# Kernel optimization log

Measured on AMD Instinct MI355X. Metric: run time of the kernel, lower is better.

The kernel has to match this reference:

```python
import math
import jax, jax.numpy as jnp
from jax import lax
import numpy as np

D_MODEL = 1024
BATCH = 4
SEQ = 4096
DEPTH = 4

GRID_W = 64
CTX_LEN = 256
HEAD_DIM = 64
A_HEADS = 4
A_KV_HEADS = 2
B_HEADS = 4
B_QK_DIM = HEAD_DIM // 2
C_HEADS = 4
NA_KH = 8
NA_KW = 16
S5_GROUPS = 16
S5_GROUP_CH = 16
S5_STATE = 64
S5_DT_MIN = 1e-3
S5_DT_MAX = 1e-1

A_WIDTH = A_HEADS * HEAD_DIM
A_KV_WIDTH = A_KV_HEADS * HEAD_DIM
B_WIDTH = B_HEADS * HEAD_DIM
C_WIDTH = C_HEADS * HEAD_DIM
S5_WIDTH = S5_GROUPS * S5_GROUP_CH
MIX_WIDTH = A_WIDTH + B_WIDTH + C_WIDTH + S5_WIDTH
IN_SIZES = (A_WIDTH, A_KV_WIDTH, A_KV_WIDTH, A_WIDTH,
            B_WIDTH, B_WIDTH, B_WIDTH, B_WIDTH,
            C_WIDTH, C_WIDTH, C_WIDTH, C_WIDTH,
            S5_WIDTH, S5_WIDTH)
IN_WIDTH = sum(IN_SIZES)
IN_SPLITS = tuple(int(s) for s in np.cumsum(IN_SIZES)[:-1])

Q_BLOCK = 128
ROPE_BASE = 10000.0
RMS_EPS = 1e-6
LN_EPS = 1e-5
DEEPNORM_ALPHA = (2 * DEPTH) ** 0.25
DEEPNORM_BETA = (8 * DEPTH) ** -0.25


def rms_norm(x, g):
    xf = x.astype(jnp.float32)
    y = xf * lax.rsqrt(jnp.mean(xf * xf, axis=-1, keepdims=True) + RMS_EPS)
    return (y * g).astype(x.dtype)


def layer_norm(x, g, b):
    xf = x.astype(jnp.float32)
    mu = jnp.mean(xf, axis=-1, keepdims=True)
    var = jnp.mean(jnp.square(xf - mu), axis=-1, keepdims=True)
    return ((xf - mu) * lax.rsqrt(var + LN_EPS) * g + b).astype(x.dtype)


def softmax32(s):
    return jax.nn.softmax(s.astype(jnp.float32), axis=-1)


def rope_1d(x, pos):
    half = x.shape[-1] // 2
    inv = ROPE_BASE ** (-jnp.arange(half, dtype=jnp.float32) / half)
    ang = pos.astype(jnp.float32)[:, None] * inv
    cos, sin = jnp.cos(ang).astype(x.dtype), jnp.sin(ang).astype(x.dtype)
    x1, x2 = x[..., :half], x[..., half:]
    return jnp.concatenate([x1 * cos - x2 * sin, x1 * sin + x2 * cos], axis=-1)


def rope_2d(x, row, col):
    h = x.shape[-1] // 2
    return jnp.concatenate([rope_1d(x[..., :h], row), rope_1d(x[..., h:], col)], axis=-1)


def split_heads(t, n):
    b, s, _ = t.shape
    return t.reshape(b, s, n, -1).transpose(0, 2, 1, 3)


def merge_heads(t):
    b, n, s, d = t.shape
    return t.transpose(0, 2, 1, 3).reshape(b, s, n * d)


def sweep_query_blocks(fn, qs):
    def to_blocks(q):
        qb = q.reshape(q.shape[:-2] + (q.shape[-2] // Q_BLOCK, Q_BLOCK, q.shape[-1]))
        return jnp.moveaxis(qb, -3, 0)
    out = lax.map(fn, tuple(to_blocks(q) for q in qs))
    out = jnp.moveaxis(out, 0, -3)
    return out.reshape(out.shape[:-3] + (-1, out.shape[-1]))


def attend(q, k, v, scale):
    p = softmax32(jnp.einsum('bkrqd,bktd->bkrqt', q, k) * scale).astype(v.dtype)
    return jnp.einsum('bkrqt,bktd->bkrqd', p, v)


def gqa_mixer(q_l, k_l, v_l, q_c, k_c, v_c, qn_g, kn_g, row, col, need_ctx):
    rep = A_HEADS // A_KV_HEADS
    scale = HEAD_DIM ** -0.5
    q = rope_2d(rms_norm(split_heads(q_l, A_HEADS), qn_g), row, col)
    k = rope_2d(rms_norm(split_heads(k_l, A_KV_HEADS), kn_g), row, col)
    v = split_heads(v_l, A_KV_HEADS)
    kc = rms_norm(split_heads(k_c, A_KV_HEADS), kn_g)
    vc = split_heads(v_c, A_KV_HEADS)
    k_all = jnp.concatenate([k, kc], axis=2)
    v_all = jnp.concatenate([v, vc], axis=2)

    def group(t):
        b, _, s, d = t.shape
        return t.reshape(b, A_KV_HEADS, rep, s, d)

    def ungroup(o):
        return o.reshape(o.shape[0], A_HEADS, o.shape[3], o.shape[4])

    o = sweep_query_blocks(lambda qs: attend(qs[0], k_all, v_all, scale), (group(q),))
    y_lat = merge_heads(ungroup(o))
    y_ctx = None
    if need_ctx:
        qc = group(rms_norm(split_heads(q_c, A_HEADS), qn_g))
        y_ctx = merge_heads(ungroup(attend(qc, kc, vc, scale)))
    return y_lat, y_ctx


def diff_attend(q1, q2, k1, k2, v, lam, scale):
    p1 = softmax32(jnp.einsum('bhqd,bhtd->bhqt', q1, k1) * scale)
    p2 = softmax32(jnp.einsum('bhqd,bhtd->bhqt', q2, k2) * scale)
    return jnp.einsum('bhqt,bhtd->bhqd', (p1 - lam * p2).astype(v.dtype), v)


def diff_mixer(q_l, k_l, v_l, q_c, k_c, v_c, lq1, lk1, lq2, lk2, subln_g, lam_init, row, col, need_ctx):
    scale = B_QK_DIM ** -0.5
    f32 = jnp.float32
    q = split_heads(q_l, B_HEADS)
    k = split_heads(k_l, B_HEADS)
    v = split_heads(v_l, B_HEADS)
    q1, q2 = rope_2d(q[..., :B_QK_DIM], row, col), rope_2d(q[..., B_QK_DIM:], row, col)
    k1, k2 = rope_2d(k[..., :B_QK_DIM], row, col), rope_2d(k[..., B_QK_DIM:], row, col)
    qc = split_heads(q_c, B_HEADS)
    kc = split_heads(k_c, B_HEADS)
    vc = split_heads(v_c, B_HEADS)
    kc1, kc2 = kc[..., :B_QK_DIM], kc[..., B_QK_DIM:]
    k1_all = jnp.concatenate([k1, kc1], axis=2)
    k2_all = jnp.concatenate([k2, kc2], axis=2)
    v_all = jnp.concatenate([v, vc], axis=2)
    lam = (jnp.exp(jnp.sum(lq1.astype(f32) * lk1.astype(f32)))
           - jnp.exp(jnp.sum(lq2.astype(f32) * lk2.astype(f32))) + lam_init)

    def post(o):
        return merge_heads(rms_norm(o, subln_g) * (1.0 - lam_init))

    o = sweep_query_blocks(
        lambda qs: diff_attend(qs[0], qs[1], k1_all, k2_all, v_all, lam, scale), (q1, q2))
    y_lat = post(o)
    y_ctx = None
    if need_ctx:
        y_ctx = post(diff_attend(qc[..., :B_QK_DIM], qc[..., B_QK_DIM:], kc1, kc2, vc, lam, scale))
    return y_lat, y_ctx


def na_mixer(q_l, k_l, v_l, q_c, k_c, v_c, rpb, need_ctx):
    bsz, seq, _ = q_l.shape
    rows = seq // GRID_W
    kh = min(NA_KH, rows)
    scale = HEAD_DIM ** -0.5
    q = split_heads(q_l, C_HEADS)
    k = split_heads(k_l, C_HEADS)
    v = split_heads(v_l, C_HEADS)
    kc = split_heads(k_c, C_HEADS)
    vc = split_heads(v_c, C_HEADS)

    def grid(t):
        return t.reshape(t.shape[0], t.shape[1], rows, GRID_W, t.shape[-1])

    qg, kg, vg = grid(q), grid(k), grid(v)
    wcol = jnp.arange(GRID_W)
    col_start = jnp.clip(wcol - NA_KW // 2, 0, GRID_W - NA_KW)
    col_idx = col_start[:, None] + jnp.arange(NA_KW)[None, :]
    dc_idx = col_idx - wcol[:, None] + (NA_KW - 1)

    def row_fn(args):
        r, q_row = args
        rs = jnp.clip(r - kh // 2, 0, rows - kh)
        k_win = lax.dynamic_slice_in_dim(kg, rs, kh, axis=2)[:, :, :, col_idx]
        v_win = lax.dynamic_slice_in_dim(vg, rs, kh, axis=2)[:, :, :, col_idx]
        dr_idx = rs + jnp.arange(kh) - r + (NA_KH - 1)
        bias = rpb[:, dr_idx[None, :, None], dc_idx[:, None, :]]
        s_win = jnp.einsum('bhwd,bhiwjd->bhwij', q_row, k_win) * scale + bias
        s_ctx = jnp.einsum('bhwd,bhtd->bhwt', q_row, kc) * scale
        b_, h_, w_ = s_win.shape[:3]
        p = softmax32(jnp.concatenate([s_win.reshape(b_, h_, w_, kh * NA_KW), s_ctx], axis=-1)).astype(v.dtype)
        p_win = p[..., :kh * NA_KW].reshape(b_, h_, w_, kh, NA_KW)
        p_ctx = p[..., kh * NA_KW:]
        return (jnp.einsum('bhwij,bhiwjd->bhwd', p_win, v_win)
                + jnp.einsum('bhwt,bhtd->bhwd', p_ctx, vc))

    out = lax.map(row_fn, (jnp.arange(rows), jnp.moveaxis(qg, 2, 0)))
    out = jnp.moveaxis(out, 0, 2).reshape(q.shape)
    y_lat = merge_heads(out)
    y_ctx = None
    if need_ctx:
        y_ctx = merge_heads(attend(split_heads(q_c, C_HEADS)[:, :, None], kc, vc, scale)[:, :, 0])
    return y_lat, y_ctx


def s5_discretise(a_re, a_im, log_dt, b_re, b_im):
    f32 = jnp.float32
    lam = lax.complex(a_re.astype(f32), a_im.astype(f32))
    dt = jnp.exp(log_dt.astype(f32))[:, None]
    lam_bar = jnp.exp(lam * dt)
    b = lax.complex(b_re.astype(f32), b_im.astype(f32))
    b_bar = ((lam_bar - 1.0) / lam)[..., None] * b
    return lam_bar, b_bar


def _ssm_combine(e1, e2):
    a1, b1 = e1
    a2, b2 = e2
    return a1 * a2, a2 * b1 + b2


def s5_scan(u, lam_bar, b_bar, h0, reverse):
    bu = jnp.einsum('gpc,blgc->blgp', b_bar, u.astype(jnp.complex64))
    if reverse:
        bu = jnp.flip(bu, axis=1)
    if h0 is not None:
        bu = bu.at[:, 0].add(lam_bar * h0)
    a = jnp.broadcast_to(lam_bar, bu.shape)
    _, h = lax.associative_scan(_ssm_combine, (a, bu), axis=1)
    h_last = h[:, -1]
    if reverse:
        h = jnp.flip(h, axis=1)
    return h, h_last


def s5_mixer(u_l, u_c, a_re, a_im, log_dt, b_re, b_im, c_re, c_im, d_skip, w_glu, need_ctx):
    f32 = jnp.float32

    def to_groups(u):
        return u.reshape(u.shape[0], u.shape[1], S5_GROUPS, S5_GROUP_CH)

    ug, ucg = to_groups(u_l), to_groups(u_c)
    disc_f = s5_discretise(a_re[0], a_im[0], log_dt[0], b_re[0], b_im[0])
    disc_b = s5_discretise(a_re[1], a_im[1], log_dt[1], b_re[1], b_im[1])
    c_f = lax.complex(c_re[0].astype(f32), c_im[0].astype(f32))
    c_b = lax.complex(c_re[1].astype(f32), c_im[1].astype(f32))

    def readout(h_f, h_b, u):
        y = (jnp.einsum('gcp,blgp->blgc', c_f, h_f).real
             + jnp.einsum('gcp,blgp->blgc', c_b, h_b).real)
        y = y.reshape(u.shape).astype(u.dtype) + d_skip * u
        z = jax.nn.gelu(y) @ w_glu
        z_val, z_gate = jnp.split(z, 2, axis=-1)
        return z_val * jax.nn.sigmoid(z_gate)

    hc_f, hf_last = s5_scan(ucg, disc_f[0], disc_f[1], None, False)
    hc_b, hb_last = s5_scan(ucg, disc_b[0], disc_b[1], None, True)
    hl_f, _ = s5_scan(ug, disc_f[0], disc_f[1], hf_last, False)
    hl_b, _ = s5_scan(ug, disc_b[0], disc_b[1], hb_last, True)
    y_lat = readout(hl_f, hl_b, u_l)
    y_ctx = readout(hc_f, hc_b, u_c) if need_ctx else None
    return y_lat, y_ctx

# ... rest of the reference not shown
```

## Files before the change

kernel.hip:

```cpp
#include <hip/hip_runtime.h>
#include <hip/hip_cooperative_groups.h>
#include <cstdint>
#include <cstdio>
#include <math.h>
namespace cg = cooperative_groups;

constexpr int D = 1024, NB = 4, S = 4096, NL = 4, GW = 64, CT = 256;
constexpr int T = S + CT;
constexpr int MT = NB * T;
constexpr int NP = 3328;
constexpr int AQ = 0, AK = 256, AV = 384, AG = 512, BQ = 768, BK = 1024, BV = 1280, BG = 1536, CQ = 1792, CK = 2048, CV = 2304, CG = 2560, DU = 2816, DG = 3072;
constexpr float RMS_EPS = 1e-6f, LN_EPS = 1e-5f;
constexpr float ALPHA = 1.681792830507429f;
constexpr float LOG2E = 1.4426950408889634f;
constexpr float C2A = 0.125f * LOG2E;
constexpr float C2B = 0.17677669529663687f * LOG2E;
constexpr int NCH = T / 64;
constexpr int NWAVES = 8, NTHR = 512;

typedef unsigned short bf16_t;
typedef float f32x4 __attribute__((ext_vector_type(4)));
typedef unsigned u32x4 __attribute__((ext_vector_type(4)));
typedef unsigned u32x2 __attribute__((ext_vector_type(2)));
#define LAS __attribute__((address_space(3)))
__device__ __forceinline__ float bf2f(bf16_t v) { return __uint_as_float(((unsigned)v) << 16); }
__device__ __forceinline__ unsigned f2bf_u(float f) { unsigned u = __float_as_uint(f); return (u + 0x7fffu + ((u >> 16) & 1u)) >> 16; }
__device__ __forceinline__ bf16_t f2bf(float f) { return (bf16_t)f2bf_u(f); }
__device__ __forceinline__ unsigned pk2(float lo, float hi) { return f2bf_u(lo) | (f2bf_u(hi) << 16); }
__device__ __forceinline__ float silu_f(float v) { return v / (1.f + __expf(-v)); }
__device__ __forceinline__ float sigm_f(float v) { return 1.f / (1.f + __expf(-v)); }
__device__ __forceinline__ float gelu_tanh(float v) { return 0.5f * v * (1.f + tanhf(0.7978845608028654f * (v + 0.044715f * v * v * v))); }

__device__ __forceinline__ int opaque_v(int x) { asm volatile("" : "+v"(x)); return x; }
__device__ __forceinline__ int opaque_s(int x) { asm volatile("" : "+s"(x)); return x; }
struct Params {
    const float *x, *c, *ctx, *c_ctx, *w_ada, *b_ada, *w_in, *w_out, *ln_g, *ln_b, *qn_g, *kn_g, *lq1, *lk1, *lq2, *lk2, *subln_g, *rpb;
    const float *a_re, *a_im, *log_dt, *b_re, *b_im, *c_re, *c_im, *s5_d, *w_glu;
    float* xl;
    float* xc;
    float* mod;
    float* tabA;
    float* tabB;
    bf16_t* Win_t;
    bf16_t* Wout_t;
    bf16_t* Wglu_t;
    bf16_t* A;
    bf16_t* P;
    bf16_t* ys5;
    float* Sbuf;
    bf16_t* Hinb;
    bf16_t* Ttab; bf16_t* Etab; bf16_t* Ftab; float* apow; float* lampow;
    unsigned* ctl;
    float* disc;
};
struct KArgs { const float* in[27]; float* out; unsigned char* ws; };
constexpr size_t al256(size_t x) { return (x + 255) & ~(size_t)255; }
constexpr size_t O_CTL = 0, O_XC = O_CTL + (1 << 20), O_MOD = O_XC + al256((size_t)NB * CT * D * 4), O_TABA = O_MOD + al256((size_t)NL * 5 * 3 * D * 4), O_TABB = O_TABA + 8192,
    O_WIN = O_TABB + 4096, O_WOUT = O_WIN + al256((size_t)NL * NP * D * 2), O_WGLU = O_WOUT + al256((size_t)NL * D * D * 2), O_A = O_WGLU + al256((size_t)NL * 512 * 256 * 2),
    O_P = O_A + al256((size_t)MT * D * 2), O_YS5 = O_P + al256((size_t)MT * NP * 2), O_SBUF = O_YS5 + al256((size_t)MT * 256 * 2), O_HINB = O_SBUF + al256((size_t)NB * 16 * 272 * 256 * 4), O_TTAB = O_HINB + al256((size_t)NB * 16 * 272 * 256 * 2),
    O_ETAB = O_TTAB + al256((size_t)NL * 16 * 31 * 256 * 2), O_FTAB = O_ETAB + al256((size_t)NL * 16 * 2 * 128 * 256 * 2), O_LAM16 = O_FTAB + al256((size_t)NL * 16 * 2 * 256 * 128 * 2),
    O_LAMPOW = O_LAM16 + al256((size_t)NL * 2 * 16 * 64 * 32 * 4), O_SMALL = O_LAMPOW + al256((size_t)NL * 2 * 16 * 64 * 34 * 4);
constexpr int SM_N[18] = {NL * D, NL * D, NL * 64, NL * 64, NL * 32, NL * 32, NL * 32, NL * 32, NL * 64, NL * 4 * 15 * 31, NL * 2 * 16 * 64, NL * 2 * 16 * 64, NL * 2 * 16, NL * 2 * 16 * 64 * 16, NL * 2 * 16 * 64 * 16, NL * 2 * 16 * 16 * 64, NL * 2 * 16 * 16 * 64, NL * 256};
constexpr int sm_off(int i) { int o = 0; for (int k = 0; k < i; ++k) o += (SM_N[k] + 63) & ~63; return o; }
constexpr size_t O_DISC = O_SMALL + al256((size_t)sm_off(18) * 4);
constexpr size_t O_END = O_DISC + al256((size_t)NL * 2 * 16 * 64 * 34 * 4);
template <class Tp> __device__ __forceinline__ Tp* opaque_p(Tp* x) { asm volatile("" : "+s"(x)); return x; }
__device__ __forceinline__ Params make_params(const KArgs& ka, bool prologue) {
    Params p;
    const float** f = (const float**)&p;
    if (prologue) { for (int i = 0; i < 27; ++i) f[i] = ka.in[i]; }
    else {
        for (int i = 0; i < 27; ++i) f[i] = nullptr;
        const float* sm = (const float*)(opaque_p(ka.ws) + O_SMALL);
        p.ln_g = sm + sm_off(0); p.ln_b = sm + sm_off(1); p.qn_g = sm + sm_off(2); p.kn_g = sm + sm_off(3); p.lq1 = sm + sm_off(4); p.lk1 = sm + sm_off(5); p.lq2 = sm + sm_off(6); p.lk2 = sm + sm_off(7);
        p.subln_g = sm + sm_off(8); p.rpb = sm + sm_off(9); p.a_re = sm + sm_off(10); p.a_im = sm + sm_off(11); p.log_dt = sm + sm_off(12); p.b_re = sm + sm_off(13); p.b_im = sm + sm_off(14);
        p.c_re = sm + sm_off(15); p.c_im = sm + sm_off(16); p.s5_d = sm + sm_off(17);
    }
    unsigned char* ws = opaque_p(ka.ws);
    p.xl = opaque_p(ka.out); p.xc = (float*)(ws + O_XC); p.mod = (float*)(ws + O_MOD); p.tabA = (float*)(ws + O_TABA); p.tabB = (float*)(ws + O_TABB);
    p.Win_t = (bf16_t*)(ws + O_WIN); p.Wout_t = (bf16_t*)(ws + O_WOUT); p.Wglu_t = (bf16_t*)(ws + O_WGLU); p.A = (bf16_t*)(ws + O_A); p.P = (bf16_t*)(ws + O_P);
    p.ys5 = (bf16_t*)(ws + O_YS5); p.Sbuf = (float*)(ws + O_SBUF); p.Hinb = (bf16_t*)(ws + O_HINB); p.Ttab = (bf16_t*)(ws + O_TTAB); p.Etab = (bf16_t*)(ws + O_ETAB); p.Ftab = (bf16_t*)(ws + O_FTAB); p.apow = (float*)(ws + O_LAM16); p.lampow = (float*)(ws + O_LAMPOW); p.ctl = (unsigned*)(ws + O_CTL); p.disc = (float*)(ws + O_DISC);
    return p;
}
__device__ __forceinline__ float* xrow(const Params& p, int m) { const int b = m / T, t = m - b * T; return t < S ? p.xl + ((size_t)b * S + t) * D : p.xc + ((size_t)b * CT + (t - S)) * D; }
__device__ __forceinline__ int modrow(int m) { const int b = m / T, t = m - b * T; return t < S ? b : 4; }
namespace pg8 {
#define PG8_LAS __attribute__((address_space(3)))
typedef unsigned short bf16_t;
typedef short bf16x8 __attribute__((ext_vector_type(8)));
typedef float f32x4 __attribute__((ext_vector_type(4)));
typedef unsigned u32x4 __attribute__((ext_vector_type(4)));
constexpr int BM = 256, BK = 64, HALF = 128, HTB = HALF * BK * 2  , STAGE_BYTES = 8 * HTB, NXCD = 8, WGM = 8;

__host__ __device__ __forceinline__ int lds_byte(int r, int c) { const int st = (r >> 4) * 2 + (c >> 5), rr = r & 15, cc = c & 31, ob = rr * 64 + cc * 2; return st * 1024 + (ob ^ (((ob >> 9) & 1) << 5)); }
__host__ __device__ __forceinline__ void stage_rc(int b, int& R, int& C) { const int st = b / 1024, sb = b % 1024, swz = sb ^ (((sb >> 9) & 1) << 5); R = (st >> 1) * 16 + swz / 64; C = (st & 1) * 32 + (swz % 64) / 2; }
__host__ __device__ __forceinline__ int perm32(int rho) { const int n = rho >> 4, i = rho & 15; return 8 * (i >> 2) + 4 * n + (i & 3); }

struct Unit { int pm, pn; };
struct Gemm { const bf16_t* A; const bf16_t* Bt; int M, N, K; };

struct StaticOrder {
    int nM, nN, nwg, G, c;
    __host__ __device__ void init(int M, int N, int G_, int c_) { nM = M / BM; nN = N / BM; nwg = nM * nN; G = G_; c = c_; }
    __host__ __device__ bool next(int i, Unit& u) const {
        const long L = (long)i * G + c; if (L >= nwg) return false;
        int wgid = (int)L; { const int q = nwg / NXCD, r = nwg % NXCD, xcd = wgid % NXCD, off = wgid / NXCD; wgid = (xcd < r ? xcd * (q + 1) : r * (q + 1) + (xcd - r) * q) + off; }
        const int nig = WGM * nN, gid = wgid / nig, fm = gid * WGM, gsz = (nM - fm) < WGM ? (nM - fm) : WGM;
        u.pm = fm + ((wgid % nig) % gsz); u.pn = (wgid % nig) / gsz; return true;
    }
    __device__ __forceinline__ void a_ready(const Unit&) const {}
    __device__ __forceinline__ void done(const Unit&) const {}
};

__device__ __forceinline__ unsigned cvt_pk_bf16(float lo, float hi) { unsigned r; asm volatile("v_cvt_pk_bf16_f32 %0, %1, %2" : "=v"(r) : "v"(lo), "v"(hi)); return r; }
// ... 278 lines not shown
#pragma unroll 8
    for (int i = 0; i < 32; ++i) { const int kk = 2 * i + (lane >> 5); scr[kk * 33 + (lane & 31)] = W[(size_t)(k0 + kk) * N + lbase + (lane & 31)]; }
    asm volatile("s_waitcnt lgkmcnt(0)" ::: "memory");
    const int c = lane & 7;
#pragma unroll
    for (int j = 0; j < 4; ++j) {
        const int n = (lane >> 3) + 8 * j; const int fq = n >> 3, nn = (n >> 2) & 1, e = n & 3;
        const int lo = pt == 0 ? n : pt == 1 ? 16 * nn + 4 * fq + e : 16 * (fq >> 1) + 8 * nn + 4 * (fq & 1) + e;
        const LAS float* s = scr + (8 * c) * 33 + lo;
        u32x4 o; o.x = pk2(s[0 * 33], s[1 * 33]); o.y = pk2(s[2 * 33], s[3 * 33]); o.z = pk2(s[4 * 33], s[5 * 33]); o.w = pk2(s[6 * 33], s[7 * 33]);
        *(u32x4*)(WT + (size_t)(nphys0 + n) * K + k0 + 8 * c) = o;
    }
    asm volatile("s_waitcnt lgkmcnt(0)" ::: "memory");
}
__device__ __forceinline__ void phase_prologue(const Params& p, const KArgs& ka, LAS unsigned char* lds, int gw, int ngw, int wave, int lane) {
    {
        float* sm = (float*)(ka.ws + O_SMALL);
#pragma unroll
        for (int i = 0; i < 18; ++i) { const float* src = ka.in[8 + i]; float* dst = sm + sm_off(i); for (int e = gw * 64 + lane; e < SM_N[i]; e += ngw * 64) dst[e] = src[e]; }
    }
    LAS float* sc5 = (LAS float*)lds;
    LAS float* scr = (LAS float*)(lds + 20480 + wave * 9216);
    for (int i = threadIdx.x; i < 5 * D; i += NTHR) { const float v = i < 4 * D ? p.c[i] : p.c_ctx[i - 4 * D]; sc5[i] = v / (1.f + expf(-v)); }
    __syncthreads();
    for (int it = gw; it < NL * 48; it += ngw) {
        const int l = it / 48, j = (it % 48) * 64 + lane;
        const float* w = p.w_ada + (size_t)l * D * 3 * D + j;
        float a0 = 0.f, a1 = 0.f, a2 = 0.f, a3 = 0.f, a4 = 0.f;
#pragma unroll 8
        for (int k = 0; k < D; ++k) { const float wv = w[(size_t)k * 3 * D]; a0 += sc5[k] * wv; a1 += sc5[D + k] * wv; a2 += sc5[2 * D + k] * wv; a3 += sc5[3 * D + k] * wv; a4 += sc5[4 * D + k] * wv; }
        const float bb = p.b_ada[l * 3 * D + j]; float* o = p.mod + (size_t)l * 5 * 3 * D + j;
        o[0] = a0 + bb; o[3 * D] = a1 + bb; o[6 * D] = a2 + bb; o[9 * D] = a3 + bb; o[12 * D] = a4 + bb;
    }
    for (int i = gw * 64 + lane; i < 64 * 16 + 64 * 8; i += ngw * 64) {
        if (i < 1024) { const int pos = i >> 4, k = i & 15; const float an = (float)pos * powf(10000.f, -(float)k / 16.f); p.tabA[2 * i] = cosf(an); p.tabA[2 * i + 1] = sinf(an); }
        else { const int j = i - 1024, pos = j >> 3, k = j & 7; const float an = (float)pos * powf(10000.f, -(float)k / 8.f); p.tabB[2 * j] = cosf(an); p.tabB[2 * j + 1] = sinf(an); }
    }
    constexpr int I_IN = 16 * 104, I_OUT = 16 * 32, I_GLU = 4 * 16, I_L = I_IN + I_OUT + I_GLU;
    for (int it = gw; it < NL * I_L; it += ngw) {
        const int l = it / I_L; int r = it % I_L;
        if (r < I_IN) {
            const int kb = r / 104, nb = r % 104, c = 32 * nb, pn = c >> 8, bj = (c >> 7) & 1, wc = (c >> 5) & 3;
            const int pt = (pn == 0 || (pn == 1 && wc < 2)) ? 1 : (pn == 3 || pn == 4) ? 2 : 0;
            transpose_item(p.w_in + (size_t)l * D * NP, D, NP, p.Win_t + (size_t)l * NP * D, kb, c, 256 * pn + 64 * wc + 32 * bj, pt, scr, lane);
        } else if ((r -= I_IN) < I_OUT) {
            const int kb = r / 32, nb = r % 32;
            transpose_item(p.w_out + (size_t)l * D * D, D, D, p.Wout_t + (size_t)l * D * D, kb, 32 * nb, 32 * nb, 0, scr, lane);
        } else {
            r -= I_OUT; const int kb = r / 16, nb = r % 16, c = 32 * nb, pn = c >> 8, bj = (c >> 7) & 1, wc = (c >> 5) & 3;
            transpose_item(p.w_glu + (size_t)l * 256 * 512, 256, 512, p.Wglu_t + (size_t)l * 512 * 256, kb, c, 256 * bj + 128 * pn + 32 * wc, 0, scr, lane);
        }
    }
}
__device__ __forceinline__ void phase_rows(const Params& p, int l_prev, int l_next, int gw, int ngw, int lane) {
    for (int m = gw; m < MT; m += ngw) {
        const int b = m / T, t = m - b * T; const bool lat = t < S;
        if (l_next == NL && !lat) continue;
        float* xr = lat ? p.xl + ((size_t)b * S + t) * D : p.xc + ((size_t)b * CT + (t - S)) * D;
        f32x4 v[4];
        if (l_prev < 0) {
            const float* src = lat ? p.x + ((size_t)b * S + t) * D : p.ctx + ((size_t)b * CT + (t - S)) * D;
#pragma unroll
            for (int j = 0; j < 4; ++j) { v[j] = *(const f32x4*)(src + 4 * lane + 256 * j); *(f32x4*)(xr + 4 * lane + 256 * j) = v[j]; }
        } else {
            float s = 0.f;
#pragma unroll
// ... 216 lines not shown
        const int orow = crow(r, hi); const float a1 = wsf[orow];
        if (VAR == 1) { const float a2 = wsf[32 + orow]; ost[orow * 64 + r32] = o[0][r] * a1 - o2[0][r] * a2; ost[orow * 64 + 32 + r32] = o[1][r] * a1 - o2[1][r] * a2; }
        else { ost[orow * 64 + r32] = o[0][r] * a1; ost[orow * 64 + 32 + r32] = o[1][r] * a1; }
    }
    asm volatile("s_waitcnt lgkmcnt(0)" ::: "memory");
    const size_t mrow0 = rowb + u.qrow0 + wid * 32;
#pragma unroll
    for (int i = 0; i < 4; ++i) {
        const int row = i * 8 + (lane >> 3), ch = lane & 7;
        const f32x4 x0 = *(const LAS f32x4*)(ost + row * 64 + ch * 8), x1 = *(const LAS f32x4*)(ost + row * 64 + ch * 8 + 4);
        float v[8] = {x0[0], x0[1], x0[2], x0[3], x1[0], x1[1], x1[2], x1[3]};
        if (VAR == 1) {
            float ss = 0.f;
#pragma unroll
            for (int e = 0; e < 8; ++e) ss += v[e] * v[e];
            ss += __shfl_xor(ss, 1); ss += __shfl_xor(ss, 2); ss += __shfl_xor(ss, 4);
            const float rs = rsqrtf(ss * (1.f / 64.f) + RMS_EPS) * lc.one_m_lam_init;
            const f32x4 g0 = *(const f32x4*)(p.subln_g + lc.l * 64 + ch * 8), g1 = *(const f32x4*)(p.subln_g + lc.l * 64 + ch * 8 + 4);
            const float gg[8] = {g0[0], g0[1], g0[2], g0[3], g1[0], g1[1], g1[2], g1[3]};
#pragma unroll
            for (int e = 0; e < 8; ++e) v[e] *= rs * gg[e];
        }
        const u32x4 gt = *(const u32x4*)(p.P + (mrow0 + row) * NP + GOFF + u.h * 64 + ch * 8);
        u32x4 w;
#pragma unroll
        for (int e = 0; e < 4; ++e) { const float ga = __uint_as_float(gt[e] << 16), gb = __uint_as_float(gt[e] & 0xffff0000u); w[e] = cvtpk(v[2 * e] * ga, v[2 * e + 1] * gb); }
        *(u32x4*)(p.A + (mrow0 + row) * D + YOFF + u.h * 64 + ch * 8) = w;
    }
    asm volatile("s_waitcnt lgkmcnt(0)\n\ts_barrier" ::: "memory");
#undef ATT_TROW
#undef ATT_DMA
}

__device__ __forceinline__ void attn_phase(const Params& p, int l, LAS unsigned char* lds, int v, int G, int tid_in) {
    float d1 = 0.f, d2 = 0.f;
    for (int i = 0; i < 32; ++i) { d1 += p.lq1[l * 32 + i] * p.lk1[l * 32 + i]; d2 += p.lq2[l * 32 + i] * p.lk2[l * 32 + i]; }
    const float lam_init = 0.8f - 0.6f * expf(-0.3f * (float)l);
    LayerConst lc{l, expf(d1) - expf(d2) + lam_init, 1.f - lam_init};
    const bool need_ctx = l < NL - 1;
    for (int uidx = v; uidx < 256; uidx += G) {
        { UnitDesc u; u.var = 0; u.b = uidx >> 6; u.kvh = (uidx >> 5) & 1; u.h = u.kvh * 2 + ((uidx >> 4) & 1); u.qrow0 = (uidx & 15) * 256; u.f0 = 0; u.n0 = 68; u.f1 = 0; u.n1 = 0; attn_unit<0>(p, u, lc, lds, tid_in); }
        { UnitDesc u; u.var = 1; u.b = uidx >> 6; u.h = (uidx >> 4) & 3; u.kvh = u.h; u.qrow0 = (uidx & 15) * 256; u.f0 = 0; u.n0 = 68; u.f1 = 0; u.n1 = 0; attn_unit<1>(p, u, lc, lds, tid_in); }
        { UnitDesc u; u.var = 2; u.b = uidx >> 6; u.h = (uidx >> 4) & 3; u.kvh = u.h; const int qb = uidx & 15; u.qrow0 = qb * 256;
          const int ra = min(max(4 * qb - 4, 0), 56), rb = min(max(4 * qb + 3 - 4, 0), 56) + 8; u.f0 = 64; u.n0 = 4; u.f1 = ra; u.n1 = rb - ra; attn_unit<2>(p, u, lc, lds, tid_in); }
    }
    if (need_ctx) {
        for (int uidx = v; uidx < 48; uidx += G) {
            const int var = uidx >> 4, b = (uidx >> 2) & 3, h = uidx & 3;
            UnitDesc u; u.var = var; u.b = b; u.h = h; u.kvh = var == 0 ? (h >> 1) : h; u.qrow0 = S; u.f0 = 64; u.n0 = 4; u.f1 = 0; u.n1 = 0;
            if (var == 0) attn_unit<0>(p, u, lc, lds, tid_in); else if (var == 1) attn_unit<1>(p, u, lc, lds, tid_in); else attn_unit<2>(p, u, lc, lds, tid_in);
        }
    }
}
}
namespace s5m {
typedef short bf16x8 __attribute__((ext_vector_type(8)));
constexpr int NCK = T / 16;
constexpr int TT_SZ = 31 * 256, E_SZ = 2 * 128 * 256, F_SZ = 2 * 256 * 128;
#define S5_MFMA(a, b, c) __builtin_amdgcn_mfma_f32_16x16x32_bf16(a, b, c, 0, 0, 0)
__device__ __forceinline__ void build_a(const Params& p, int gw, int ngw, int lane) {
    for (int it = gw * 64 + lane; it < NL * 2 * 16 * 64; it += ngw * 64) {
        const size_t ip = (size_t)it; const int ig = it >> 6;
        float* dsc = p.disc + ip * 34;
        const double ar = p.a_re[ip], ai = p.a_im[ip], dt = exp((double)p.log_dt[ig]);
        const double e = exp(ar * dt), lr = e * cos(ai * dt), li = e * sin(ai * dt);
        const double nr = lr - 1.0, ni = li, den = ar * ar + ai * ai; const double cr = (nr * ar + ni * ai) / den, ci = (ni * ar - nr * ai) / den;
        dsc[0] = (float)lr; dsc[1] = (float)li;
        for (int c = 0; c < 16; ++c) { const double br = p.b_re[ip * 16 + c], bi = p.b_im[ip * 16 + c]; dsc[2 + c] = (float)(cr * br - ci * bi); dsc[18 + c] = (float)(cr * bi + ci * br); }
        double pr = 1.0, pi = 0.0; float* lp = p.lampow + ip * 34;
        for (int k = 0; k <= 16; ++k) { lp[2 * k] = (float)pr; lp[2 * k + 1] = (float)pi; if (k < 16) { const double tr = pr * lr - pi * li, ti = pr * li + pi * lr; pr = tr; pi = ti; } }
        const double a_r = pr, a_i = pi; double qr = pr, qi = pi; float* ap = p.apow + ip * 32;
        for (int j = 1; j <= 16; ++j) { ap[2 * (j - 1)] = (float)qr; ap[2 * (j - 1) + 1] = (float)qi; const double tr = qr * a_r - qi * a_i, ti = qr * a_i + qi * a_r; qr = tr; qi = ti; }
    }
}
__device__ __forceinline__ void build_b(const Params& p, int gw, int ngw, int lane) {
    constexpr int NE = NL * 16 * 2 * 128 * 32;
    for (int it = gw * 64 + lane; it < NE; it += ngw * 64) {
        {
            const int half = it & 1, s = (it >> 1) & 15, row = (it >> 5) & 127, dir = (it >> 12) & 1, lg = it >> 13, g = lg & 15, l = lg >> 4;
            const int part = row & 1, st = row >> 1; const size_t ip = (size_t)((l * 2 + dir) * 16 + g) * 64 + st;
            const int k = dir == 0 ? 15 - s : s; const float wr = p.lampow[ip * 34 + 2 * k], wi = p.lampow[ip * 34 + 2 * k + 1];
            float v[8];
#pragma unroll
            for (int c = 0; c < 8; ++c) { const float br = p.disc[ip * 34 + 2 + half * 8 + c], bi = p.disc[ip * 34 + 18 + half * 8 + c]; v[c] = part == 0 ? wr * br - wi * bi : wr * bi + wi * br; }
            u32x4 o; o.x = pk2(v[0], v[1]); o.y = pk2(v[2], v[3]); o.z = pk2(v[4], v[5]); o.w = pk2(v[6], v[7]);
            *(u32x4*)(p.Etab + (size_t)it * 8) = o;
        }
        {
            const int k8 = it & 15, row = (it >> 4) & 255, dir = (it >> 12) & 1, lg = it >> 13, g = lg & 15, l = lg >> 4;
            const int st0 = k8 * 4, t = row >> 4, c = row & 15; const size_t ig = (size_t)((l * 2 + dir) * 16 + g);
            const int k = dir == 0 ? t + 1 : 16 - t;
            float v[8];
#pragma unroll
            for (int j = 0; j < 4; ++j) {
                const size_t ip = ig * 64 + st0 + j; const float wr = p.lampow[ip * 34 + 2 * k], wi = p.lampow[ip * 34 + 2 * k + 1];
                const float cr = p.c_re[(ig * 16 + c) * 64 + st0 + j], ci = p.c_im[(ig * 16 + c) * 64 + st0 + j];
                v[2 * j] = cr * wr - ci * wi; v[2 * j + 1] = -(cr * wi + ci * wr);
            }
            u32x4 o; o.x = pk2(v[0], v[1]); o.y = pk2(v[2], v[3]); o.z = pk2(v[4], v[5]); o.w = pk2(v[6], v[7]);
            *(u32x4*)(p.Ftab + (size_t)it * 8) = o;
        }
    }
    for (int it = gw * 64 + lane; it < NL * 16 * 31 * 256; it += ngw * 64) {
        const int cc = it & 15, c = (it >> 4) & 15, ti = (it >> 8) % 31, lg = it / (31 * 256), g = lg & 15, l = lg >> 4;
        float acc = 0.f;
        for (int dir = 0; dir < 2; ++dir) {
            if ((dir == 0 && ti < 15) || (dir == 1 && ti > 15)) continue;
            const int tau = dir == 0 ? ti - 15 : 15 - ti;
            const size_t ig = (size_t)((l * 2 + dir) * 16 + g);
            const float* cre = p.c_re + (ig * 16 + c) * 64; const float* cim = p.c_im + (ig * 16 + c) * 64;
            for (int st = 0; st < 64; ++st) {
                const size_t ip = ig * 64 + st;
                const float wr = p.lampow[ip * 34 + 2 * tau], wi = p.lampow[ip * 34 + 2 * tau + 1];
                const float br = p.disc[ip * 34 + 2 + cc], bi = p.disc[ip * 34 + 18 + cc];
                const float xr = wr * br - wi * bi, xi = wr * bi + wi * br;
                acc += cre[st] * xr - cim[st] * xi;
            }
        }
        p.Ttab[(size_t)it] = f2bf(acc);
    }
}
constexpr int L_HIN = 0, L_UT = NCK * 512, L_S5END = L_UT + 2 * 8192;
template <int CTRL> __device__ __forceinline__ float dppf(float x) { return __int_as_float(__builtin_amdgcn_update_dpp(0, __float_as_int(x), CTRL, 0xf, 0xf, true)); }
template <int CTRL> __device__ __forceinline__ void hs_stage(f32x4& X, float a0r, float a0i, float a1r, float a1i) {
    const float y0 = dppf<CTRL>(X[0]), y1 = dppf<CTRL>(X[1]), y2 = dppf<CTRL>(X[2]), y3 = dppf<CTRL>(X[3]);
    X[0] += a0r * y0 - a0i * y1; X[1] += a0r * y1 + a0i * y0; X[2] += a1r * y2 - a1i * y3; X[3] += a1r * y3 + a1i * y2;
}
template <int DIR> __device__ __forceinline__ void scan_tile(f32x4& X, f32x4& Cin, const float (&a1)[2][2], const float (&apos)[2][2], int lane, int nn) {
    constexpr int B = DIR == 0 ? 0x110 : 0x100;
    float p0r = a1[0][0], p0i = a1[0][1], p1r = a1[1][0], p1i = a1[1][1];
    hs_stage<B + 1>(X, p0r, p0i, p1r, p1i);
    { const float t0 = p0r * p0r - p0i * p0i, t1 = 2.f * p0r * p0i, t2 = p1r * p1r - p1i * p1i, t3 = 2.f * p1r * p1i; p0r = t0; p0i = t1; p1r = t2; p1i = t3; }
    hs_stage<B + 2>(X, p0r, p0i, p1r, p1i);
    { const float t0 = p0r * p0r - p0i * p0i, t1 = 2.f * p0r * p0i, t2 = p1r * p1r - p1i * p1i, t3 = 2.f * p1r * p1i; p0r = t0; p0i = t1; p1r = t2; p1i = t3; }
    hs_stage<B + 4>(X, p0r, p0i, p1r, p1i);
    { const float t0 = p0r * p0r - p0i * p0i, t1 = 2.f * p0r * p0i, t2 = p1r * p1r - p1i * p1i, t3 = 2.f * p1r * p1i; p0r = t0; p0i = t1; p1r = t2; p1i = t3; }
    hs_stage<B + 8>(X, p0r, p0i, p1r, p1i);
    f32x4 Tt;
    Tt[0] = X[0] + apos[0][0] * Cin[0] - apos[0][1] * Cin[1]; Tt[1] = X[1] + apos[0][0] * Cin[1] + apos[0][1] * Cin[0];
    Tt[2] = X[2] + apos[1][0] * Cin[2] - apos[1][1] * Cin[3]; Tt[3] = X[3] + apos[1][0] * Cin[3] + apos[1][1] * Cin[2];
    f32x4 Ex; const bool first = DIR == 0 ? nn == 0 : nn == 15;
#pragma unroll
    for (int i = 0; i < 4; ++i) { const float sh = dppf<B + 1>(Tt[i]); Ex[i] = first ? Cin[i] : sh; }
    const int src = DIR == 0 ? ((lane & 48) | 15) : (lane & 48);
#pragma unroll
    for (int i = 0; i < 4; ++i) Cin[i] = __shfl(Tt[i], src);
    X = Ex;
}
__device__ __forceinline__ void unit(const Params& p, int l, int b, int g, LAS unsigned char* lds, int tid_in) {
    const int tid = opaque_v(tid_in), lane = tid & 63, wave = __builtin_amdgcn_readfirstlane(tid >> 6), nn = lane & 15, kg = lane >> 4;
    const size_t rowb = (size_t)b * T;
    LAS unsigned char* HIN = lds + L_HIN; LAS unsigned char* UT = lds + L_UT;
// ... 76 lines not shown
#pragma unroll
            for (int kb = 0; kb < 8; ++kb) { const bf16x8 bfr = S5_UFRAG(cb, kb); a0 = S5_MFMA(at[0][kb], bfr, a0); a1 = S5_MFMA(at[1][kb], bfr, a1); }
#pragma unroll
            for (int kb = 0; kb < 8; ++kb) { const bf16x8 hf = *(const LAS bf16x8*)(HIN + n * 512 + (((kb * 4 + kg) ^ nn) * 16)); a0 = S5_MFMA(afq[0][kb], hf, a0); a1 = S5_MFMA(afq[1][kb], hf, a1); }
#pragma unroll
            for (int rb = 0; rb < 2; ++rb) {
                const int t = wave * 2 + rb; const f32x4 a = rb == 0 ? a0 : a1;
                const u32x2 uu = *(const LAS u32x2*)(UT + (cb & 1) * 8192 + nn * 512 + (((t * 2 + (kg >> 1)) ^ nn) * 16) + (kg & 1) * 8);
                const float u0 = __uint_as_float(uu.x << 16), u1 = __uint_as_float(uu.x & 0xffff0000u), u2 = __uint_as_float(uu.y << 16), u3 = __uint_as_float(uu.y & 0xffff0000u);
                u32x2 w; w.x = pk2(gelu_tanh(a[0] + d0 * u0), gelu_tanh(a[1] + d1 * u1)); w.y = pk2(gelu_tanh(a[2] + d2 * u2), gelu_tanh(a[3] + d3 * u3));
                *(u32x2*)(p.ys5 + (rowb + n * 16 + t) * 256 + g * 16 + kg * 4) = w;
            }
            if (cb + 1 < 17) S5_UWRITE(cb + 1, r1);
            __syncthreads();
            r1 = r2; r2 = r0;
        }
    }
#undef S5_ULOAD
#undef S5_UWRITE
#undef S5_UFRAG
#undef S5_SHADDR
}
}
#define XB_TMO      128
#define XB_XCNT(j)  (256  + 64 * (j))
#define XB_XSUB(j)  (1280 + 64 * (j))
#define XB_XGEN(j)  (2304 + 64 * (j))
#define XB_TOP      3328
#define XB_TOPGEN   3392
#define XCD_BAR_WORDS 3456
#define XB_SPIN_CAP (1u << 18)
constexpr int CW_BAR = 4096;
constexpr int CTL_ZERO_BYTES = 65536;
__device__ __forceinline__ unsigned xb_ld(unsigned* p)              { return __hip_atomic_load(p, __ATOMIC_RELAXED, __HIP_MEMORY_SCOPE_AGENT); }
__device__ __forceinline__ unsigned xb_add(unsigned* p, unsigned v) { return __hip_atomic_fetch_add(p, v, __ATOMIC_RELAXED, __HIP_MEMORY_SCOPE_AGENT); }
__device__ __forceinline__ unsigned xb_xcc_id() { return (unsigned)__builtin_amdgcn_s_getreg((3 << 11) | 20) & 0xFu; }
#define XB_SPIN(cond, bar) do { unsigned _sp = 0; while (cond) { __builtin_amdgcn_s_sleep(1); \
    if ((++_sp & 255u) == 0u) { if (xb_ld(&(bar)[XB_TMO])) break; if (_sp > XB_SPIN_CAP) { atomicAdd(&(bar)[XB_TMO], 1u); break; } } } } while (0)
__device__ __forceinline__ void xcd_barrier_post(unsigned* bar, bool leader) { if (leader) (void)xb_add(&bar[XB_XCNT(xb_xcc_id())], 1u); }
__device__ __forceinline__ void xcd_barrier_complete(unsigned* bar, unsigned x, unsigned& nloc, unsigned& nx) {
    const unsigned G = gridDim.x * gridDim.y * gridDim.z;
    unsigned sum, cnt, mine, sp = 0u;
    for (;;) {
        sum = 0u; cnt = 0u; mine = 0u;
#pragma unroll
        for (unsigned j = 0; j < 16; ++j) { const unsigned c = xb_ld(&bar[XB_XCNT(j)]); sum += c; cnt += (c > 0u) ? 1u : 0u; mine = (j == x) ? c : mine; }
        if (sum == G) break;
        __builtin_amdgcn_s_sleep(1);
        if ((++sp & 255u) == 0u) { if (xb_ld(&bar[XB_TMO])) break; if (sp > XB_SPIN_CAP) { atomicAdd(&bar[XB_TMO], 1u); break; } }
    }
    nloc = mine > 0u ? mine : 1u; nx = cnt > 0u ? cnt : 1u;
}
__device__ __forceinline__ void xcd_barrier(unsigned* bar, volatile LAS unsigned* st, bool leader) {
    asm volatile("s_waitcnt vmcnt(0)" ::: "memory");
    __syncthreads();
    if (leader) {
        const unsigned x = xb_xcc_id();
        __builtin_amdgcn_s_waitcnt(0);
        unsigned nloc = st[0], nx = st[1];
        if (nloc == 0u) { xcd_barrier_complete(bar, x, nloc, nx); st[0] = nloc; st[1] = nx; }
        const unsigned old = xb_add(&bar[XB_XSUB(x)], 1u);
        const unsigned gen = old / nloc;
        if (old + 1u == (gen + 1u) * nloc) {
            __builtin_amdgcn_fence(__ATOMIC_RELEASE, "agent");
            asm volatile("s_waitcnt vmcnt(0)" ::: "memory");
            const unsigned og = xb_add(&bar[XB_TOP], 1u);
// ... 23 lines not shown
    pg8::Gemm g{p.A, p.Wout_t + (size_t)l * D * D, M, D, D}; pg8::StaticOrder So; So.init(M, D, G, bx);
    pg8::EpiOutProj E{p.xl, p.xc, p.mod + (size_t)l * 5 * 3 * D};
    pg8::gemm_phase<pg8::EpiOutProj, pg8::StaticOrder, true, true>(lds, g, So, E, tid);
}
__device__ __forceinline__ void ph_glu(const Params& p, int l, LAS unsigned char* lds, int G, int bx, int tid) {
    pg8::Gemm g{p.ys5, p.Wglu_t + (size_t)l * 512 * 256, MT, 512, 256}; pg8::StaticOrder So; So.init(MT, 512, G, bx);
    pg8::EpiGlu E{p.A, p.P};
    pg8::gemm_phase<pg8::EpiGlu, pg8::StaticOrder, true, true>(lds, g, So, E, tid);
}
struct Ctx { int tid, lane, wave, G, bx, gw, ngw, v; };
__device__ __forceinline__ Ctx make_ctx(int wave0) {
    Ctx c; c.wave = opaque_s(wave0); c.lane = (int)__builtin_amdgcn_mbcnt_hi(~0u, __builtin_amdgcn_mbcnt_lo(~0u, (unsigned)opaque_v(0))); c.tid = c.wave * 64 + c.lane;
    c.G = opaque_s((int)gridDim.x); c.bx = opaque_s((int)blockIdx.x); c.gw = c.bx * NWAVES + c.wave; c.ngw = c.G * NWAVES;
    c.v = (c.G % 8 == 0) ? (c.bx % 8) * (c.G / 8) + (c.bx / 8) : c.bx;
    return c;
}
#define GRID_SYNC() do { const Ctx cb_ = make_ctx(wave0); xcd_barrier((unsigned*)(opaque_p(ka.ws) + O_CTL) + CW_BAR, (volatile LAS unsigned*)(lds + LDS_MISC), cb_.tid == 0); } while (0)
__global__ void __launch_bounds__(NTHR, 2) mega(KArgs ka) {
    extern __shared__ __attribute__((aligned(16))) unsigned char lds_raw[];
    LAS unsigned char* lds = (LAS unsigned char*)lds_raw;
    const int wave0 = __builtin_amdgcn_readfirstlane((int)threadIdx.x >> 6);
    if (threadIdx.x < 64) ((LAS unsigned*)(lds + LDS_MISC))[threadIdx.x] = 0u;
    __syncthreads();
    xcd_barrier_post((unsigned*)(ka.ws + O_CTL) + CW_BAR, threadIdx.x == 0);
    { const Params pp = make_params(ka, true);
      { const Ctx c = make_ctx(wave0); phase_prologue(pp, ka, lds, c.gw, c.ngw, c.wave, c.lane); s5m::build_a(pp, c.gw, c.ngw, c.lane); }
      cg::this_grid().sync();
      { const Ctx c = make_ctx(wave0); s5m::build_b(pp, c.gw, c.ngw, c.lane); phase_rows(pp, -1, 0, c.gw, c.ngw, c.lane); } }
    GRID_SYNC();
#pragma nounroll
    for (int l = 0; l < NL; ++l) {
        { const Ctx c = make_ctx(wave0); const Params p = make_params(ka, false); ph_inproj(p, l, lds, c.G, c.bx, c.tid); }
        GRID_SYNC();
        { const Ctx c = make_ctx(wave0); const Params p = make_params(ka, false); att::attn_phase(p, l, lds, c.v, c.G, c.tid); }
        { const Ctx c = make_ctx(wave0); const Params p = make_params(ka, false); for (int u = c.v; u < NB * 16; u += c.G) s5m::unit(p, l, u >> 4, u & 15, lds, c.tid); }
        GRID_SYNC();
        { const Ctx c = make_ctx(wave0); const Params p = make_params(ka, false); ph_glu(p, l, lds, c.G, c.bx, c.tid); }
        GRID_SYNC();
        { const Ctx c = make_ctx(wave0); const Params p = make_params(ka, false); ph_outproj(p, l, lds, c.G, c.bx, c.tid); }
        GRID_SYNC();
        { const Ctx c = make_ctx(wave0); const Params p = make_params(ka, false); phase_rows(p, l, l + 1, c.gw, c.ngw, c.lane); }
        if (l + 1 < NL) GRID_SYNC();
    }
}

extern "C" void kernel_launch(void* const* d_in, const int* in_sizes, int n_in, void* d_out, int out_size, void* d_ws, size_t ws_size, hipStream_t stream) {
    static int grid = 0;
    if (grid == 0) {
        int dev = 0, cus = 0, per_cu = 0;
        (void)hipGetDevice(&dev); (void)hipDeviceGetAttribute(&cus, hipDeviceAttributeMultiprocessorCount, dev);
        (void)hipFuncSetAttribute((const void*)mega, hipFuncAttributeMaxDynamicSharedMemorySize, LDS_BYTES);
        if (hipOccupancyMaxActiveBlocksPerMultiprocessor(&per_cu, (const void*)mega, NTHR, LDS_BYTES) != hipSuccess || per_cu < 1) { per_cu = 1; (void)hipGetLastError(); }
        if (per_cu > 1) per_cu = 1;
        grid = (cus > 0 ? cus : 256) * per_cu;
    }
    KArgs ka{};
    for (int i = 0; i < 27; ++i) ka.in[i] = (const float*)d_in[i];
    ka.out = (float*)d_out; ka.ws = (unsigned char*)d_ws;
    if (O_END > ws_size) { fprintf(stderr, "kernel_launch: workspace too small: need %zu have %zu\n", (size_t)O_END, ws_size); return; }
    (void)hipMemsetAsync((unsigned char*)d_ws + O_CTL, 0, CTL_ZERO_BYTES, stream);
    void* args[] = {&ka};
    hipError_t e = hipLaunchCooperativeKernel((const void*)mega, dim3(grid), dim3(NTHR), args, LDS_BYTES, stream);
    if (e != hipSuccess) fprintf(stderr, "cooperative launch failed: %s (grid %d)\n", hipGetErrorString(e), grid);
}
```

Measured before the change: 2.841 ms.

## Split attention phase into per-variant loops and dynamic work queues for S5/NA units

Attention units A and B keep their static strided assignment, but each variant now runs in its own loop instead of being interleaved per index. S5 scan units and neighbourhood/context attention units are handed out through atomic work queues so blocks that finish early take the remaining work, aimed at reducing load imbalance before the grid barrier. The per-layer differential-attention lambda is precomputed once in the prologue rather than by every block. The S5 Toeplitz table build now accumulates complex powers recursively instead of reading lampow per tap, which cuts prologue work. The queue counters depend on the control area being zeroed on each launch and add an atomic plus two block syncs per popped unit.

```diff
diff --git a/kernel.hip b/kernel.hip
--- a/kernel.hip
+++ b/kernel.hip
@@ -52,6 +52,7 @@
     bf16_t* Ttab; bf16_t* Etab; bf16_t* Ftab; float* apow; float* lampow;
     unsigned* ctl;
     float* disc;
+    float* lamv;
 };
 struct KArgs { const float* in[27]; float* out; unsigned char* ws; };
 constexpr size_t al256(size_t x) { return (x + 255) & ~(size_t)255; }
@@ -63,7 +64,8 @@
 constexpr int SM_N[18] = {NL * D, NL * D, NL * 64, NL * 64, NL * 32, NL * 32, NL * 32, NL * 32, NL * 64, NL * 4 * 15 * 31, NL * 2 * 16 * 64, NL * 2 * 16 * 64, NL * 2 * 16, NL * 2 * 16 * 64 * 16, NL * 2 * 16 * 64 * 16, NL * 2 * 16 * 16 * 64, NL * 2 * 16 * 16 * 64, NL * 256};
 constexpr int sm_off(int i) { int o = 0; for (int k = 0; k < i; ++k) o += (SM_N[k] + 63) & ~63; return o; }
 constexpr size_t O_DISC = O_SMALL + al256((size_t)sm_off(18) * 4);
-constexpr size_t O_END = O_DISC + al256((size_t)NL * 2 * 16 * 64 * 34 * 4);
+constexpr size_t O_LAMV = O_DISC + al256((size_t)NL * 2 * 16 * 64 * 34 * 4);
+constexpr size_t O_END = O_LAMV + 256;
 template <class Tp> __device__ __forceinline__ Tp* opaque_p(Tp* x) { asm volatile("" : "+s"(x)); return x; }
 __device__ __forceinline__ Params make_params(const KArgs& ka, bool prologue) {
     Params p;
@@ -79,7 +81,7 @@
     unsigned char* ws = opaque_p(ka.ws);
     p.xl = opaque_p(ka.out); p.xc = (float*)(ws + O_XC); p.mod = (float*)(ws + O_MOD); p.tabA = (float*)(ws + O_TABA); p.tabB = (float*)(ws + O_TABB);
     p.Win_t = (bf16_t*)(ws + O_WIN); p.Wout_t = (bf16_t*)(ws + O_WOUT); p.Wglu_t = (bf16_t*)(ws + O_WGLU); p.A = (bf16_t*)(ws + O_A); p.P = (bf16_t*)(ws + O_P);
-    p.ys5 = (bf16_t*)(ws + O_YS5); p.Sbuf = (float*)(ws + O_SBUF); p.Hinb = (bf16_t*)(ws + O_HINB); p.Ttab = (bf16_t*)(ws + O_TTAB); p.Etab = (bf16_t*)(ws + O_ETAB); p.Ftab = (bf16_t*)(ws + O_FTAB); p.apow = (float*)(ws + O_LAM16); p.lampow = (float*)(ws + O_LAMPOW); p.ctl = (unsigned*)(ws + O_CTL); p.disc = (float*)(ws + O_DISC);
+    p.ys5 = (bf16_t*)(ws + O_YS5); p.Sbuf = (float*)(ws + O_SBUF); p.Hinb = (bf16_t*)(ws + O_HINB); p.Ttab = (bf16_t*)(ws + O_TTAB); p.Etab = (bf16_t*)(ws + O_ETAB); p.Ftab = (bf16_t*)(ws + O_FTAB); p.apow = (float*)(ws + O_LAM16); p.lampow = (float*)(ws + O_LAMPOW); p.ctl = (unsigned*)(ws + O_CTL); p.disc = (float*)(ws + O_DISC); p.lamv = (float*)(ws + O_LAMV);
     return p;
 }
 __device__ __forceinline__ float* xrow(const Params& p, int m) { const int b = m / T, t = m - b * T; return t < S ? p.xl + ((size_t)b * S + t) * D : p.xc + ((size_t)b * CT + (t - S)) * D; }
@@ -424,6 +426,11 @@
         const float bb = p.b_ada[l * 3 * D + j]; float* o = p.mod + (size_t)l * 5 * 3 * D + j;
         o[0] = a0 + bb; o[3 * D] = a1 + bb; o[6 * D] = a2 + bb; o[9 * D] = a3 + bb; o[12 * D] = a4 + bb;
     }
+    if (gw == 0 && lane < NL) {
+        float d1 = 0.f, d2 = 0.f;
+        for (int i = 0; i < 32; ++i) { d1 += p.lq1[lane * 32 + i] * p.lk1[lane * 32 + i]; d2 += p.lq2[lane * 32 + i] * p.lk2[lane * 32 + i]; }
+        p.lamv[lane] = expf(d1) - expf(d2) + (0.8f - 0.6f * expf(-0.3f * (float)lane));
+    }
     for (int i = gw * 64 + lane; i < 64 * 16 + 64 * 8; i += ngw * 64) {
         if (i < 1024) { const int pos = i >> 4, k = i & 15; const float an = (float)pos * powf(10000.f, -(float)k / 16.f); p.tabA[2 * i] = cosf(an); p.tabA[2 * i + 1] = sinf(an); }
         else { const int j = i - 1024, pos = j >> 3, k = j & 7; const float an = (float)pos * powf(10000.f, -(float)k / 8.f); p.tabB[2 * j] = cosf(an); p.tabB[2 * j + 1] = sinf(an); }
@@ -706,25 +713,21 @@
 #undef ATT_DMA
 }
 
-__device__ __forceinline__ void attn_phase(const Params& p, int l, LAS unsigned char* lds, int v, int G, int tid_in) {
-    float d1 = 0.f, d2 = 0.f;
-    for (int i = 0; i < 32; ++i) { d1 += p.lq1[l * 32 + i] * p.lk1[l * 32 + i]; d2 += p.lq2[l * 32 + i] * p.lk2[l * 32 + i]; }
-    const float lam_init = 0.8f - 0.6f * expf(-0.3f * (float)l);
-    LayerConst lc{l, expf(d1) - expf(d2) + lam_init, 1.f - lam_init};
-    const bool need_ctx = l < NL - 1;
-    for (int uidx = v; uidx < 256; uidx += G) {
-        { UnitDesc u; u.var = 0; u.b = uidx >> 6; u.kvh = (uidx >> 5) & 1; u.h = u.kvh * 2 + ((uidx >> 4) & 1); u.qrow0 = (uidx & 15) * 256; u.f0 = 0; u.n0 = 68; u.f1 = 0; u.n1 = 0; attn_unit<0>(p, u, lc, lds, tid_in); }
-        { UnitDesc u; u.var = 1; u.b = uidx >> 6; u.h = (uidx >> 4) & 3; u.kvh = u.h; u.qrow0 = (uidx & 15) * 256; u.f0 = 0; u.n0 = 68; u.f1 = 0; u.n1 = 0; attn_unit<1>(p, u, lc, lds, tid_in); }
-        { UnitDesc u; u.var = 2; u.b = uidx >> 6; u.h = (uidx >> 4) & 3; u.kvh = u.h; const int qb = uidx & 15; u.qrow0 = qb * 256;
-          const int ra = min(max(4 * qb - 4, 0), 56), rb = min(max(4 * qb + 3 - 4, 0), 56) + 8; u.f0 = 64; u.n0 = 4; u.f1 = ra; u.n1 = rb - ra; attn_unit<2>(p, u, lc, lds, tid_in); }
-    }
-    if (need_ctx) {
-        for (int uidx = v; uidx < 48; uidx += G) {
-            const int var = uidx >> 4, b = (uidx >> 2) & 3, h = uidx & 3;
-            UnitDesc u; u.var = var; u.b = b; u.h = h; u.kvh = var == 0 ? (h >> 1) : h; u.qrow0 = S; u.f0 = 64; u.n0 = 4; u.f1 = 0; u.n1 = 0;
-            if (var == 0) attn_unit<0>(p, u, lc, lds, tid_in); else if (var == 1) attn_unit<1>(p, u, lc, lds, tid_in); else attn_unit<2>(p, u, lc, lds, tid_in);
-        }
-    }
+__device__ __forceinline__ LayerConst make_lc(const Params& p, int l) {
+    const float lam_init = 0.8f - 0.6f * __expf(-0.3f * (float)l);
+    return LayerConst{l, p.lamv[l], 1.f - lam_init};
+}
+__device__ __forceinline__ void unit_a(const Params& p, const LayerConst& lc, int uidx, LAS unsigned char* lds, int tid_in) {
+    UnitDesc u; u.var = 0; u.b = uidx >> 6; u.kvh = (uidx >> 5) & 1; u.h = u.kvh * 2 + ((uidx >> 4) & 1); u.qrow0 = (uidx & 15) * 256; u.f0 = 0; u.n0 = 68; u.f1 = 0; u.n1 = 0; attn_unit<0>(p, u, lc, lds, tid_in); }
+__device__ __forceinline__ void unit_b(const Params& p, const LayerConst& lc, int uidx, LAS unsigned char* lds, int tid_in) {
+    UnitDesc u; u.var = 1; u.b = uidx >> 6; u.h = (uidx >> 4) & 3; u.kvh = u.h; u.qrow0 = (uidx & 15) * 256; u.f0 = 0; u.n0 = 68; u.f1 = 0; u.n1 = 0; attn_unit<1>(p, u, lc, lds, tid_in); }
+__device__ __forceinline__ void unit_c(const Params& p, const LayerConst& lc, int uidx, LAS unsigned char* lds, int tid_in) {
+    UnitDesc u; u.var = 2; u.b = uidx >> 6; u.h = (uidx >> 4) & 3; u.kvh = u.h; const int qb = uidx & 15; u.qrow0 = qb * 256;
+    const int ra = min(max(4 * qb - 4, 0), 56), rb = min(max(4 * qb + 3 - 4, 0), 56) + 8; u.f0 = 64; u.n0 = 4; u.f1 = ra; u.n1 = rb - ra; attn_unit<2>(p, u, lc, lds, tid_in); }
+__device__ __forceinline__ void unit_ctx(const Params& p, const LayerConst& lc, int uidx, LAS unsigned char* lds, int tid_in) {
+    const int var = uidx >> 4, b = (uidx >> 2) & 3, h = uidx & 3;
+    UnitDesc u; u.var = var; u.b = b; u.h = h; u.kvh = var == 0 ? (h >> 1) : h; u.qrow0 = S; u.f0 = 64; u.n0 = 4; u.f1 = 0; u.n1 = 0;
+    if (var == 0) attn_unit<0>(p, u, lc, lds, tid_in); else if (var == 1) attn_unit<1>(p, u, lc, lds, tid_in); else attn_unit<2>(p, u, lc, lds, tid_in);
 }
 }
 namespace s5m {
@@ -775,23 +778,27 @@
             *(u32x4*)(p.Ftab + (size_t)it * 8) = o;
         }
     }
-    for (int it = gw * 64 + lane; it < NL * 16 * 31 * 256; it += ngw * 64) {
-        const int cc = it & 15, c = (it >> 4) & 15, ti = (it >> 8) % 31, lg = it / (31 * 256), g = lg & 15, l = lg >> 4;
-        float acc = 0.f;
+    for (int it = gw * 64 + lane; it < NL * 16 * 256; it += ngw * 64) {
+        const int cc = it & 15, c = (it >> 4) & 15, lg = it >> 8, g = lg & 15, l = lg >> 4;
+        float kf[16], kb[16];
+#pragma unroll
+        for (int t = 0; t < 16; ++t) { kf[t] = 0.f; kb[t] = 0.f; }
+#pragma unroll
         for (int dir = 0; dir < 2; ++dir) {
-            if ((dir == 0 && ti < 15) || (dir == 1 && ti > 15)) continue;
-            const int tau = dir == 0 ? ti - 15 : 15 - ti;
             const size_t ig = (size_t)((l * 2 + dir) * 16 + g);
             const float* cre = p.c_re + (ig * 16 + c) * 64; const float* cim = p.c_im + (ig * 16 + c) * 64;
             for (int st = 0; st < 64; ++st) {
                 const size_t ip = ig * 64 + st;
-                const float wr = p.lampow[ip * 34 + 2 * tau], wi = p.lampow[ip * 34 + 2 * tau + 1];
-                const float br = p.disc[ip * 34 + 2 + cc], bi = p.disc[ip * 34 + 18 + cc];
-                const float xr = wr * br - wi * bi, xi = wr * bi + wi * br;
-                acc += cre[st] * xr - cim[st] * xi;
-            }
-        }
-        p.Ttab[(size_t)it] = f2bf(acc);
+                const float lr = p.disc[ip * 34], li = p.disc[ip * 34 + 1], br = p.disc[ip * 34 + 2 + cc], bi = p.disc[ip * 34 + 18 + cc];
+                float wr = cre[st] * br - cim[st] * bi, wi = cre[st] * bi + cim[st] * br;
+#pragma unroll
+                for (int t = 0; t < 16; ++t) { if (dir == 0) kf[t] += wr; else kb[t] += wr; const float nr = wr * lr - wi * li, ni = wr * li + wi * lr; wr = nr; wi = ni; }
+            }
+        }
+        bf16_t* o = p.Ttab + (size_t)lg * TT_SZ + c * 16 + cc;
+#pragma unroll
+        for (int t = 1; t < 16; ++t) { o[(15 + t) * 256] = f2bf(kf[t]); o[(15 - t) * 256] = f2bf(kb[t]); }
+        o[15 * 256] = f2bf(kf[0] + kb[0]);
     }
 }
 constexpr int L_HIN = 0, L_UT = NCK * 512, L_S5END = L_UT + 2 * 8192;
@@ -934,6 +941,7 @@
 #define XB_SPIN_CAP (1u << 18)
 constexpr int CW_BAR = 4096;
 constexpr int CTL_ZERO_BYTES = 65536;
+constexpr int CW_QUEUE = 8192;
 __device__ __forceinline__ unsigned xb_ld(unsigned* p)              { return __hip_atomic_load(p, __ATOMIC_RELAXED, __HIP_MEMORY_SCOPE_AGENT); }
 __device__ __forceinline__ unsigned xb_add(unsigned* p, unsigned v) { return __hip_atomic_fetch_add(p, v, __ATOMIC_RELAXED, __HIP_MEMORY_SCOPE_AGENT); }
 __device__ __forceinline__ unsigned xb_xcc_id() { return (unsigned)__builtin_amdgcn_s_getreg((3 << 11) | 20) & 0xFu; }
@@ -1023,8 +1031,20 @@
     for (int l = 0; l < NL; ++l) {
         { const Ctx c = make_ctx(wave0); const Params p = make_params(ka, false); ph_inproj(p, l, lds, c.G, c.bx, c.tid); }
         GRID_SYNC();
-        { const Ctx c = make_ctx(wave0); const Params p = make_params(ka, false); att::attn_phase(p, l, lds, c.v, c.G, c.tid); }
-        { const Ctx c = make_ctx(wave0); const Params p = make_params(ka, false); for (int u = c.v; u < NB * 16; u += c.G) s5m::unit(p, l, u >> 4, u & 15, lds, c.tid); }
+        { const Ctx c = make_ctx(wave0); const Params p = make_params(ka, false); const att::LayerConst lc = att::make_lc(p, l);
+          for (int u = c.v; u < 256; u += c.G) att::unit_a(p, lc, u, lds, c.tid); }
+        { const Ctx c = make_ctx(wave0); const Params p = make_params(ka, false); const att::LayerConst lc = att::make_lc(p, l);
+          for (int u = c.v; u < 256; u += c.G) att::unit_b(p, lc, u, lds, c.tid); }
+#define QUEUE_POP(word, idxvar) do { const Ctx cq_ = make_ctx(wave0); volatile LAS unsigned* qw_ = (volatile LAS unsigned*)(lds + LDS_MISC + 64); \
+            if (cq_.tid == 0) qw_[0] = __hip_atomic_fetch_add((unsigned*)(opaque_p(ka.ws) + O_CTL) + (word), 1u, __ATOMIC_RELAXED, __HIP_MEMORY_SCOPE_AGENT); \
+            __syncthreads(); idxvar = __builtin_amdgcn_readfirstlane((int)qw_[0]); __syncthreads(); } while (0)
+#pragma nounroll
+        for (;;) { int idx; QUEUE_POP(CW_QUEUE + 128 * l, idx); if (idx >= NB * 16) break;
+            const Ctx c = make_ctx(wave0); const Params p = make_params(ka, false); s5m::unit(p, l, idx >> 4, idx & 15, lds, c.tid); }
+#pragma nounroll
+        for (;;) { int idx; QUEUE_POP(CW_QUEUE + 128 * l + 64, idx); if (idx >= 256 + (l < NL - 1 ? 48 : 0)) break;
+            const Ctx c = make_ctx(wave0); const Params p = make_params(ka, false); const att::LayerConst lc = att::make_lc(p, l);
+            if (idx < 256) att::unit_c(p, lc, idx, lds, c.tid); else att::unit_ctx(p, lc, idx - 256, lds, c.tid); }
         GRID_SYNC();
         { const Ctx c = make_ctx(wave0); const Params p = make_params(ka, false); ph_glu(p, l, lds, c.G, c.bx, c.tid); }
         GRID_SYNC();
```

Result: faster. 2.664 ms (-6.2%).
